# Optimization experiments

Hardware: AMD Instinct MI355X
Metric: run time of the kernel (lower is better)

Reference implementation:

```python
"""Hybrid decoder trunk, one inference step for two request groups sharing weights.

Each of the DEPTH layers is: x += W_o [GatedDeltaNet(h) ; ChunkGMLP(h)], h = RMSNorm(x)
(parallel head groups reading one combined input projection), then x += SqReLU-MLP(RMSNorm(x)).
A final RMSNorm closes the trunk.

Inputs:
  x_prompt    (BATCH, SEQ, D_MODEL)            new sequences, positions 0..SEQ-1
  x_sample    (DEC_BATCH, DEC_SEQ, D_MODEL)    new tokens at positions PAST_LEN..PAST_LEN+DEC_SEQ-1
  state_delta (DEPTH, DEC_BATCH, H_A, DK, DV)  gated-delta recurrent matrix per layer/head
  state_conv  (DEPTH, DEC_BATCH, CONV_W-1, QKV_DIM) last pre-conv q/k/v rows per layer
  weights (leading DEPTH axis where per-layer)
Outputs (tuple):
  y_prompt              (BATCH, SEQ, D_MODEL)
  y_sample              (DEC_BATCH, DEC_SEQ, D_MODEL)
  new_delta_prompt      (DEPTH, BATCH, H_A, DK, DV)
  new_conv_prompt       (DEPTH, BATCH, CONV_W-1, QKV_DIM)
  new_delta_sample      (DEPTH, DEC_BATCH, H_A, DK, DV)
  new_conv_sample       (DEPTH, DEC_BATCH, CONV_W-1, QKV_DIM)
  new_gmlp_v_sample     (DEPTH, DEC_BATCH, DEC_SEQ, W_B)  normalised v rows of the new gMLP chunk
"""
import math
import jax, jax.numpy as jnp
from jax import lax

D_MODEL = 1024
BATCH = 8
SEQ = 2048
DEPTH = 4
DEC_BATCH = 128
DEC_SEQ = 1

MIX_W = D_MODEL
H_A = D_MODEL // 256
DK = 128
DV = 128
W_A = H_A * DV
QKV_DIM = 2 * H_A * DK + H_A * DV
CONV_W = 4
DN_CHUNK = 64
W_B = MIX_W - W_A
H_B = 4
DH_B = W_B // H_B
GM_CHUNK = 128
D_FF = 4 * D_MODEL
OFF_G = QKV_DIM
OFF_A = OFF_G + W_A
OFF_B = OFF_A + H_A
OFF_U = OFF_B + H_A
OFF_V = OFF_U + W_B
PROJ_DIM = OFF_V + W_B
EPS = 1e-6


def rmsnorm(x, g):
    xf = x.astype(jnp.float32)
    y = xf * lax.rsqrt(jnp.mean(xf * xf, axis=-1, keepdims=True) + EPS)
    return (y * g.astype(jnp.float32)).astype(x.dtype)


def l2norm(x):
    return x * lax.rsqrt(jnp.sum(x * x, axis=-1, keepdims=True) + EPS)


def causal_conv(x, buf, w):
    L = x.shape[1]
    xp = jnp.concatenate([buf.astype(x.dtype), x], axis=1)
    y = xp[:, 0:L] * w[0]
    for j in range(1, CONV_W):
        y = y + xp[:, j:j + L] * w[j]
    return y, xp[:, L:]


def gated_delta_chunked(q, k, v, gdec, beta, S0):
    B, L, H, _ = q.shape
    C = DN_CHUNK
    N = L // C
    q = q.reshape(B, N, C, H, DK)
    k = k.reshape(B, N, C, H, DK)
    v = v.reshape(B, N, C, H, DV)
    beta = beta.reshape(B, N, C, H)
    gc = jnp.cumsum(gdec.reshape(B, N, C, H), axis=2)
    gct = jnp.swapaxes(gc, 2, 3)
    idx = jnp.arange(C)
    lower = idx[:, None] >= idx[None, :]
    strict = idx[:, None] > idx[None, :]
    diff = gct[..., :, None] - gct[..., None, :]
    decay = jnp.where(lower, jnp.exp(jnp.where(lower, diff, 0.0)), 0.0)
    k_beta = k * beta[..., None]
    v_beta = v * beta[..., None]
    kk = jnp.einsum('bnihd,bnjhd->bnhij', k_beta, k) * decay
    eye = jnp.eye(C, dtype=jnp.float32)
    A = eye + jnp.where(strict, kk, 0.0)
    T = lax.linalg.triangular_solve(A, jnp.broadcast_to(eye, A.shape), left_side=True,
                                    lower=True, unit_diagonal=True)
    u = jnp.einsum('bnhij,bnjhd->bnhid', T, v_beta)
    w = jnp.einsum('bnhij,bnjhd->bnhid', T, k_beta * jnp.exp(gc)[..., None])
    qk = jnp.einsum('bnihd,bnjhd->bnhij', q, k) * decay

    def step(S, inp):
        q_n, k_n, u_n, w_n, qk_n, g_n = inp
        v_new = u_n - jnp.einsum('bhid,bhde->bhie', w_n, S)
        o = (jnp.einsum('bihd,bhde->bhie', q_n, S) * jnp.exp(g_n)[..., None]
             + jnp.einsum('bhij,bhje->bhie', qk_n, v_new))
        g_last = g_n[..., -1]
        k_dec = k_n * jnp.swapaxes(jnp.exp(g_last[..., None] - g_n), 1, 2)[..., None]
        S = S * jnp.exp(g_last)[..., None, None] + jnp.einsum('bihd,bhie->bhde', k_dec, v_new)
        return S, o

    xs = (jnp.moveaxis(q, 1, 0), jnp.moveaxis(k, 1, 0), jnp.moveaxis(u, 1, 0),
          jnp.moveaxis(w, 1, 0), jnp.moveaxis(qk, 1, 0), jnp.moveaxis(gct, 1, 0))
    S, o = lax.scan(step, S0, xs)
    o = jnp.transpose(o, (1, 0, 3, 2, 4)).reshape(B, L, H, DV)
    return o, S


def gated_delta_recurrent(q, k, v, gdec, beta, S0):
    def step(S, inp):
        q_t, k_t, v_t, g_t, b_t = inp
        S = S * jnp.exp(g_t)[..., None, None]
        kv = jnp.einsum('bhd,bhde->bhe', k_t, S)
        delta = (v_t - kv) * b_t[..., None]
        S = S + jnp.einsum('bhd,bhe->bhde', k_t, delta)
        o = jnp.einsum('bhd,bhde->bhe', q_t, S)
        return S, o

    xs = (jnp.moveaxis(q, 1, 0), jnp.moveaxis(k, 1, 0), jnp.moveaxis(v, 1, 0),
          jnp.moveaxis(gdec, 1, 0), jnp.moveaxis(beta, 1, 0))
    S, o = lax.scan(step, S0, xs)
    return jnp.moveaxis(o, 0, 1), S


def spatial_gate(u, vb, w_s, b_s):
    B, L, _ = u.shape
    c = min(L, GM_CHUNK)
    idx = jnp.arange(c)
    wm = jnp.where(idx[:, None] >= idx[None, :], w_s[:, :c, :c], 0.0).astype(vb.dtype)
    vc = vb.reshape(B, L // c, c, H_B, DH_B)
    s = jnp.einsum('hij,bnjhd->bnihd', wm, vc) + jnp.swapaxes(b_s[:, :c], 0, 1)[:, :, None].astype(vb.dtype)
    return u * s.reshape(B, L, W_B)


def mixer(h, conv_buf, S0, w_in, conv_w, A_log, dt_bias, o_norm_g, v_norm_g, w_s, b_s, w_o, chunked):
    B, L, _ = h.shape
    p = h @ w_in
    qkv, new_buf = causal_conv(p[..., :QKV_DIM], conv_buf, conv_w)
    qkv = jax.nn.silu(qkv).astype(jnp.float32)
    q = l2norm(qkv[..., :H_A * DK].reshape(B, L, H_A, DK)) * (DK ** -0.5)
    k = l2norm(qkv[..., H_A * DK:2 * H_A * DK].reshape(B, L, H_A, DK))
    v = qkv[..., 2 * H_A * DK:].reshape(B, L, H_A, DV)
    a = p[..., OFF_A:OFF_B].astype(jnp.float32)
    bl = p[..., OFF_B:OFF_U].astype(jnp.float32)
    gdec = -jnp.exp(A_log.astype(jnp.float32)) * jax.nn.softplus(a + dt_bias.astype(jnp.float32))
    beta = jax.nn.sigmoid(bl)
    S0f = S0.astype(jnp.float32)
    if chunked:
        o, S = gated_delta_chunked(q, k, v, gdec, beta, S0f)
    else:
        o, S = gated_delta_recurrent(q, k, v, gdec, beta, S0f)
    gate = p[..., OFF_G:OFF_A].astype(jnp.float32).reshape(B, L, H_A, DV)
    o_a = (rmsnorm(o, o_norm_g) * jax.nn.silu(gate)).reshape(B, L, W_A).astype(h.dtype)
    u = p[..., OFF_U:OFF_V]
    vb = rmsnorm(p[..., OFF_V:], v_norm_g)
    o_b = spatial_gate(u, vb, w_s, b_s)
    y = jnp.concatenate([o_a, o_b], axis=-1) @ w_o
    return y, new_buf, S.astype(S0.dtype), vb


def ffn(h, w_up, w_down):
    return jnp.square(jax.nn.relu(h @ w_up)) @ w_down


def setup_inputs(seed: int = 0) -> dict:
    key = jax.random.key(seed)
    ks = jax.random.split(key, 20)
    f32 = jnp.float32

    def nrm(k, shape, scale):
        return jax.random.normal(k, shape, f32) * scale

    dt = jnp.exp(jax.random.uniform(ks[8], (DEPTH, H_A), f32, math.log(1e-3), math.log(1e-1)))
    return {
        'x_prompt': nrm(ks[0], (BATCH, SEQ, D_MODEL), 1.0),
        'x_sample': nrm(ks[1], (DEC_BATCH, DEC_SEQ, D_MODEL), 1.0),
        'state_delta': nrm(ks[2], (DEPTH, DEC_BATCH, H_A, DK, DV), 0.05),
        'state_conv': nrm(ks[3], (DEPTH, DEC_BATCH, CONV_W - 1, QKV_DIM), 1.0),
        'norm_mix_g': 1.0 + nrm(ks[4], (DEPTH, D_MODEL), 0.05),
        'w_in': nrm(ks[5], (DEPTH, D_MODEL, PROJ_DIM), D_MODEL ** -0.5),
        'conv_w': nrm(ks[6], (DEPTH, CONV_W, QKV_DIM), CONV_W ** -0.5),
        'A_log': jnp.log(jax.random.uniform(ks[7], (DEPTH, H_A), f32, 1.0, 16.0)),
        'dt_bias': dt + jnp.log(-jnp.expm1(-dt)),
        'o_norm_g': 1.0 + nrm(ks[9], (DEPTH, DV), 0.05),
        'v_norm_g': 1.0 + nrm(ks[10], (DEPTH, W_B), 0.05),
        'w_s': nrm(ks[11], (DEPTH, H_B, GM_CHUNK, GM_CHUNK), GM_CHUNK ** -0.5),
        'b_s': 1.0 + nrm(ks[12], (DEPTH, H_B, GM_CHUNK), 0.1),
        'w_o': nrm(ks[13], (DEPTH, MIX_W, D_MODEL), MIX_W ** -0.5),
        'norm_ffn_g': 1.0 + nrm(ks[14], (DEPTH, D_MODEL), 0.05),
        'w_up': nrm(ks[15], (DEPTH, D_MODEL, D_FF), D_MODEL ** -0.5),
        'w_down': nrm(ks[16], (DEPTH, D_FF, D_MODEL), D_FF ** -0.5),
        'norm_f_g': 1.0 + nrm(ks[17], (D_MODEL,), 0.05),
    }


def reference(x_prompt, x_sample, state_delta, state_conv, norm_mix_g, w_in, conv_w, A_log,
              dt_bias, o_norm_g, v_norm_g, w_s, b_s, w_o, norm_ffn_g, w_up, w_down, norm_f_g):
    xp, xs = x_prompt, x_sample
    conv0 = jnp.zeros((xp.shape[0], CONV_W - 1, QKV_DIM), xp.dtype)
    S0p = jnp.zeros((xp.shape[0], H_A, DK, DV), state_delta.dtype)
    dp_list, cp_list, ds_list, cs_list, vs_list = [], [], [], [], []
    for l in range(DEPTH):
        lp = (w_in[l], conv_w[l], A_log[l], dt_bias[l], o_norm_g[l], v_norm_g[l], w_s[l], b_s[l], w_o[l])
        yp, cp, Sp, _ = mixer(rmsnorm(xp, norm_mix_g[l]), conv0, S0p, *lp, chunked=True)
        ys, cs, Ss, vrows = mixer(rmsnorm(xs, norm_mix_g[l]), state_conv[l], state_delta[l], *lp, chunked=False)
        xp = xp + yp
        xs = xs + ys
        xp = xp + ffn(rmsnorm(xp, norm_ffn_g[l]), w_up[l], w_down[l])
        xs = xs + ffn(rmsnorm(xs, norm_ffn_g[l]), w_up[l], w_down[l])
        dp_list.append(Sp)
        cp_list.append(cp)
        ds_list.append(Ss)
        cs_list.append(cs)
        vs_list.append(vrows)
    y_prompt = rmsnorm(xp, norm_f_g)
    y_sample = rmsnorm(xs, norm_f_g)
    new_delta_prompt = jnp.stack(dp_list)
    new_conv_prompt = jnp.stack(cp_list)
    new_delta_sample = jnp.stack(ds_list)
    new_conv_sample = jnp.stack(cs_list)
    new_gmlp_v_sample = jnp.stack(vs_list)
    return (y_prompt, y_sample, new_delta_prompt, new_conv_prompt, new_delta_sample, new_conv_sample, new_gmlp_v_sample)
```

## Files before the change

kernel.hip:

```cpp
#include <hip/hip_runtime.h>
#include <hip/hip_cooperative_groups.h>
#include <cstdio>
namespace cg = cooperative_groups;

#define LAS __attribute__((address_space(3)))
#define DI __device__ __forceinline__
typedef unsigned short bf16_t;
typedef short bf16x8 __attribute__((ext_vector_type(8)));
typedef float f32x4 __attribute__((ext_vector_type(4)));
typedef float f32x2 __attribute__((ext_vector_type(2)));
typedef float f32x16 __attribute__((ext_vector_type(16)));
typedef unsigned u32x4 __attribute__((ext_vector_type(4)));
typedef unsigned u32x2 __attribute__((ext_vector_type(2)));
typedef __bf16 bf2_t __attribute__((ext_vector_type(2)));

#ifndef SUBSEL
#define SUBSEL -1
#endif
#define SUB(x) (SUBSEL < 0 || SUBSEL == (x))
#ifndef SUBSEL2
#define SUBSEL2 -1
#endif
#define SUB2(x) (SUBSEL2 < 0 || SUBSEL2 == (x))
constexpr int DM = 1024, NBATCH = 8, SEQ = 2048, MP = NBATCH * SEQ, DEPTH = 4, SBATCH = 128;
constexpr int NH = 4, QKV = 1536, NP = 3072, PROJ = 3080, FF = 4096, NPS = 3088;
constexpr float EPS = 1e-6f;
constexpr int IMG_BYTES = 55296;
constexpr int LDS_BYTES = 150528;
constexpr size_t O_YP = 0, O_YS = 16777216, O_DP = 16908288, O_CP = 19005440, O_DS = 19152896, O_CS = 52707328, O_VS = 55066624;
// ... 18 lines not shown
constexpr size_t WS_EG = WS_BETA + (size_t)MP * 4 * 4;
constexpr size_t WS_IMG = WS_EG + 4096;
constexpr size_t WS_UIMG = WS_IMG + (size_t)1024 * IMG_BYTES;
constexpr size_t WS_AMIX = WS_UIMG + (size_t)1024 * 32768;
constexpr size_t WS_XS = WS_AMIX + (size_t)MP * DM * 2;
constexpr size_t WS_PS = WS_XS + (size_t)SBATCH * DM * 4;
constexpr size_t WS_QS = WS_PS + (size_t)SBATCH * NPS * 4;
constexpr size_t WS_KS = WS_QS + (size_t)SBATCH * 512 * 4;
constexpr size_t WS_VS = WS_KS + (size_t)SBATCH * 512 * 4;
constexpr size_t WS_GS = WS_VS + (size_t)SBATCH * 512 * 4;
constexpr size_t WS_BS = WS_GS + (size_t)SBATCH * 4 * 4;
constexpr size_t WS_AMIXS = WS_BS + (size_t)SBATCH * 4 * 4;
constexpr size_t WS_HS = WS_AMIXS + (size_t)SBATCH * DM * 4;
constexpr size_t WS_XP = WS_HS + (size_t)SBATCH * FF * 4;
constexpr size_t WS_VSS = WS_XP + (size_t)4 * SBATCH * DM * 4;
constexpr size_t WS_END = WS_VSS + (size_t)MP * 8 * 4;
static_assert(WS_QN + 2 * (size_t)MP * 512 * 2 == WS_KNT, "union");
static_assert(WS_END <= (size_t)536870912, "workspace");

DI unsigned pk2(float lo, float hi) { f32x2 v = {lo, hi}; return __builtin_bit_cast(unsigned, __builtin_convertvector(v, bf2_t)); }
DI float bflo(unsigned w) { return __uint_as_float(w << 16); }
DI float bfhi(unsigned w) { return __uint_as_float(w & 0xffff0000u); }
DI float bf2f(bf16_t b) { return __uint_as_float(((unsigned)b) << 16); }
DI bf16_t f2bf(float f) { return (bf16_t)(pk2(f, 0.f) & 0xffffu); }
DI float xlane(float v, int srclane) { return __builtin_bit_cast(float, __builtin_amdgcn_ds_bpermute(srclane << 2, __builtin_bit_cast(int, v))); }
DI float wave_sum(float v, int lane) {
#pragma unroll
    for (int o = 1; o < 64; o <<= 1) v += xlane(v, lane ^ o);
    return v;
}
DI float silu_f(float x) { return x * __builtin_amdgcn_rcpf(1.f + __expf(-x)); }
// ... 138 lines not shown
#pragma unroll
                for (int bj = 0; bj < 2; ++bj) { f32x4 v0 = acc[ai][bj][m][0] * rs, v1 = acc[ai][bj][m][1] * rs;
                    if (act) {
#pragma unroll
                        for (int j = 0; j < 4; ++j) { const float a = fmaxf(v0[j], 0.f), b = fmaxf(v1[j], 0.f); v0[j] = a * a; v1[j] = b * b; } }
                    if (og != nullptr && (u.pn == 6 || u.pn == 7)) { const float* gp = og + ((col0 + bj * HALF) & 127); const f32x4 g0 = *(const f32x4*)gp, g1 = *(const f32x4*)(gp + 4);
#pragma unroll
                        for (int j = 0; j < 4; ++j) { v0[j] = silu_f(v0[j]) * g0[j]; v1[j] = silu_f(v1[j]) * g1[j]; } }
                    u32x4 w; w.x = pk2(v0[0], v0[1]); w.y = pk2(v0[2], v0[3]); w.z = pk2(v1[0], v1[1]); w.w = pk2(v1[2], v1[3]);
                    *(u32x4*)(rowp + bj * HALF) = w;
                    vs += (v0[0] * v0[0] + v0[1] * v0[1]) + (v0[2] * v0[2] + v0[3] * v0[3]) + (v1[0] * v1[0] + v1[1] * v1[1]) + (v1[2] * v1[2] + v1[3] * v1[3]); }
                if (vss != nullptr && u.pn >= 10) { { const int ln = fq * 16 + fr; vs += xlane(vs, ln ^ 16); vs += xlane(vs, ln ^ 32); } if (fq == 0) vss[(size_t)row * 8 + (u.pn - 10) * 4 + wc] = vs; } }
    }
};
struct EpiResid {
    const float* base; float* out; bf16_t* xb; float* ssq;
    DI void operator()(const f32x4 (&acc)[2][2][4][2], const Unit& u, int wr, int wc, int fr, int fq) const {
        const int row0 = u.pm * BM + wr * 64 + fr, col0 = u.pn * BM + wc * 32 + 8 * fq;
#pragma unroll
        for (int ai = 0; ai < 2; ++ai)
#pragma unroll
            for (int m = 0; m < 4; ++m) { const int row = row0 + ai * HALF + m * 16; const size_t off = (size_t)row * DM + col0; float ss = 0.f;
#pragma unroll
                for (int bj = 0; bj < 2; ++bj) {
                    const f32x4 b0 = *(const f32x4*)(base + off + bj * HALF), b1 = *(const f32x4*)(base + off + bj * HALF + 4);
                    const f32x4 o0 = b0 + acc[ai][bj][m][0], o1 = b1 + acc[ai][bj][m][1];
                    *(f32x4*)(out + off + bj * HALF) = o0; *(f32x4*)(out + off + bj * HALF + 4) = o1;
                    u32x4 w; w.x = pk2(o0[0], o0[1]); w.y = pk2(o0[2], o0[3]); w.z = pk2(o1[0], o1[1]); w.w = pk2(o1[2], o1[3]);
                    *(u32x4*)(xb + off + bj * HALF) = w;
                    ss += (o0[0] * o0[0] + o0[1] * o0[1]) + (o0[2] * o0[2] + o0[3] * o0[3]) + (o1[0] * o1[0] + o1[1] * o1[1]) + (o1[2] * o1[2] + o1[3] * o1[3]); }
                { const int ln = fq * 16 + fr; ss += xlane(ss, ln ^ 16); ss += xlane(ss, ln ^ 32); }
                if (fq == 0) ssq[(size_t)row * 16 + u.pn * 4 + wc] = ss;
                asm volatile("" ::: "memory"); }
    }
};
}

struct Args { const float* in[18]; float* out; unsigned char* ws; int ph_lo, ph_hi; };
struct Ctx {
    const float *x_prompt, *x_sample, *state_delta, *state_conv, *norm_mix_g, *w_in, *conv_w, *A_log, *dt_bias, *o_norm_g, *v_norm_g, *w_s, *b_s, *w_o, *norm_ffn_g, *w_up, *w_down, *norm_f_g;
    float* out; unsigned char* ws;
    int lane, wave, gw, ngw;
};
#define WSP(T, off) ((T*)(c.ws + (off)))

DI void transpose_item(const float* W, int K, int N, const float* kscale, bf16_t* WT, bf16_t* WAB, int mode, int item, int nblk, LAS float* scr, int lane) {
    const int kb = item / nblk, nb = item % nblk, k0 = 64 * kb, n0 = 64 * nb;
    const int c4 = lane & 15, rsub = lane >> 4;
    const bool cval = n0 + 4 * c4 + 3 < N;
#pragma unroll 4
    for (int kk = 0; kk < 64; kk += 4) { const int row = kk + rsub;
        f32x4 v = (f32x4){0.f, 0.f, 0.f, 0.f}; if (cval) { v = *(const f32x4*)(W + (size_t)(k0 + row) * N + n0 + 4 * c4); if (kscale) v = v * kscale[k0 + row]; }
        LAS float* p = scr + row * 65 + 4 * c4; p[0] = v.x; p[1] = v.y; p[2] = v.z; p[3] = v.w; }
    asm volatile("s_waitcnt lgkmcnt(0)" ::: "memory");
    const int kc = lane & 7;
#pragma unroll
    for (int it = 0; it < 8; ++it) { const int n = 8 * it + (lane >> 3), ns = n0 + n; const LAS float* s = scr + (8 * kc) * 65 + n;
// ... 27 lines not shown
    for (int i = gt; i < SBATCH * DM; i += ngt) xs[i] = c.x_sample[i];
    bf16_t* wab = WSP(bf16_t, WS_WAB);
    for (int i = gt; i < DEPTH * 8 * DM; i += ngt) { const int l = i / (8 * DM), r = i % (8 * DM); wab[(size_t)l * 16 * DM + 8 * DM + r] = 0; }
    unsigned* wm = WSP(unsigned, WS_WM);
    for (int i = gt; i < DEPTH * 4 * 128 * 64; i += ngt) { const int e = 2 * i, ii = (e >> 7) & 127, jj = e & 127;
        const float a = ii >= jj ? c.w_s[e] : 0.f, b = ii >= jj + 1 ? c.w_s[e + 1] : 0.f; wm[i] = pk2(a, b); }
}

template <int NT, bool NORM, int EPI>
DI void sgemm_block(const Ctx& c, const float* A, int lda, int K, const bf16_t* Bt, int ncg, float* out, int ldo, LAS unsigned char* lds, const bf16_t* Bab) {
    int lane = c.lane; asm volatile("" : "+v"(lane));
    const int wave = c.wave, fr = lane & 15, fq = lane >> 4;
    LAS f32x4* red = (LAS f32x4*)lds;
    LAS float* ssr = (LAS float*)(lds + 8 * NT * 64 * 16);
    const int kw = K / 8, k0 = wave * kw;
    for (int u = blockIdx.x; u < 8 * ncg; u += gridDim.x) {
        const int rt = u & 7, cg = u >> 3;
        const bool abg = (Bab != nullptr) && (cg == ncg - 1);
        const bf16_t* bp = (abg ? Bab : Bt + (size_t)cg * NT * 16 * K) + (size_t)fr * K + k0 + 8 * fq;
        const float* ap = A + (size_t)(rt * 16 + fr) * lda + k0 + 8 * fq;
        f32x4 acc[NT]; float ss = 0.f;
#pragma unroll
        for (int nt = 0; nt < NT; ++nt) acc[nt] = (f32x4){0.f, 0.f, 0.f, 0.f};
#pragma unroll 4
        for (int k = 0; k < kw; k += 32) {
            const f32x4 a0 = *(const f32x4*)(ap + k), a1 = *(const f32x4*)(ap + k + 4);
            if (NORM) ss += (a0.x * a0.x + a0.y * a0.y) + (a0.z * a0.z + a0.w * a0.w) + (a1.x * a1.x + a1.y * a1.y) + (a1.z * a1.z + a1.w * a1.w);
            u32x4 a; a.x = pk2(a0.x, a0.y); a.y = pk2(a0.z, a0.w); a.z = pk2(a1.x, a1.y); a.w = pk2(a1.z, a1.w);
#pragma unroll
            for (int nt = 0; nt < NT; ++nt) if (nt == 0 || !abg) { const bf16x8 bf = *(const bf16x8*)(bp + (size_t)nt * 16 * K + k); acc[nt] = MFMA16(as_bf(a), bf, acc[nt]); }
        }
// ... 19 lines not shown
    }
}
DI void sgemm1(const Ctx& c, int l, LAS unsigned char* lds) {
    sgemm_block<4, true, 0>(c, WSP(float, WS_XS), DM, DM, WSP(bf16_t, WS_WIN) + (size_t)l * NP * DM, 49, WSP(float, WS_PS), NPS, lds, WSP(bf16_t, WS_WAB) + (size_t)l * 16 * DM);
}
DI void sgemm2(const Ctx& c, int l, LAS unsigned char* lds) {
    sgemm_block<2, false, 1>(c, WSP(float, WS_AMIXS), DM, DM, WSP(bf16_t, WS_WO) + (size_t)l * DM * DM, 32, WSP(float, WS_XS), DM, lds, nullptr);
}
DI void sgemm3(const Ctx& c, int l, LAS unsigned char* lds) {
    sgemm_block<4, true, 2>(c, WSP(float, WS_XS), DM, DM, WSP(bf16_t, WS_WUP) + (size_t)l * FF * DM, 64, WSP(float, WS_HS), FF, lds, nullptr);
}
DI void sgemm4(const Ctx& c, int l, LAS unsigned char* lds) {
    sgemm_block<2, false, 1>(c, WSP(float, WS_HS), FF, FF, WSP(bf16_t, WS_WDN) + (size_t)l * DM * FF, 32, WSP(float, WS_XS), DM, lds, nullptr);
}

DI void b0_task_ab(const Ctx& c, int l, int b, int n) {
    const int fr = c.lane & 15, fq = c.lane >> 4, tok0 = b * SEQ + n * 64;
    const bf16_t* ap = WSP(bf16_t, WS_XB16) + (size_t)(tok0 + fr) * DM + 8 * fq;
    const bf16_t* bp = WSP(bf16_t, WS_WAB) + (size_t)l * 16 * DM + (size_t)fr * DM + 8 * fq;
    f32x4 acc[4];
#pragma unroll
    for (int mt = 0; mt < 4; ++mt) acc[mt] = (f32x4){0.f, 0.f, 0.f, 0.f};
#pragma unroll 4
    for (int k = 0; k < DM; k += 32) {
        const bf16x8 bf = *(const bf16x8*)(bp + k);
#pragma unroll
        for (int mt = 0; mt < 4; ++mt) { const bf16x8 a = *(const bf16x8*)(ap + (size_t)mt * 16 * DM + k); acc[mt] = MFMA16(a, bf, acc[mt]); }
    }
    const float* ssq = WSP(float, WS_SSQ) + (size_t)(2 * l) * MP * 16;
    float* gb = WSP(float, WS_G); float* bb = WSP(float, WS_BETA);
    if (fr < 8) { const int hh = fr & 3; const float al = -__expf(c.A_log[l * 4 + hh]), dtb = c.dt_bias[l * 4 + hh];
#pragma unroll
        for (int mt = 0; mt < 4; ++mt)
#pragma unroll
            for (int j = 0; j < 4; ++j) { const int tok = tok0 + 16 * mt + 4 * fq + j; const float v = acc[mt][j] * rsqrtf(ssq_sum(ssq + (size_t)tok * 16) * (1.0f / DM) + EPS);
                if (fr < 4) gb[tok * 4 + hh] = al * softplus_f(v + dtb); else bb[tok * 4 + hh] = sigmoid_f(v); } }
}
constexpr int B0_STRIDE = 272, B0_WAVE_LDS = 18432;
DI void b0_task_conv(const Ctx& c, int l, int b, int n, int s, int hh, LAS unsigned char* wl) {
    int lane = c.lane; asm volatile("" : "+v"(lane));
    const int tok0 = b * SEQ + n * 64, cb = s * 512 + hh * 128, piece = lane & 15;
    const bf16_t* P = WSP(bf16_t, WS_P) + (size_t)tok0 * NP + cb + piece * 8;
#pragma unroll
    for (int k = 0; k < 17; ++k) { const int row = 4 * k + (lane >> 4);
        if (row < 67) { u32x4 v = (u32x4){0u, 0u, 0u, 0u}; if (n > 0 || row >= 3) v = *(const u32x4*)(P + (long)(row - 3) * NP);
            *(LAS u32x4*)(wl + row * B0_STRIDE + piece * 16) = v; } }
    const float* cw = c.conv_w + (size_t)l * 4 * QKV + cb;
    float wv[4][2];
#pragma unroll
    for (int j = 0; j < 4; ++j) { wv[j][0] = cw[j * QKV + lane]; wv[j][1] = cw[j * QKV + 64 + lane]; }
    if (n == 31) {
        float* ocp = c.out + O_CP + ((size_t)(l * NBATCH + b) * 3) * QKV + cb;
#pragma unroll
        for (int t = 0; t < 6; ++t) { const int idx = lane + 64 * t, row = idx >> 7, ch = idx & 127; ocp[(size_t)row * QKV + ch] = bf2f(*(const LAS bf16_t*)(wl + (64 + row) * B0_STRIDE + ch * 2)); } }
    float ss = 0.f;
#pragma unroll
    for (int hf = 0; hf < 2; ++hf)
#pragma unroll 2
    for (int i8 = 0; i8 < 8; ++i8) { const int i = hf * 8 + i8;
        u32x4 rws[4];
#pragma unroll
        for (int j = 0; j < 4; ++j) rws[j] = *(const LAS u32x4*)(wl + (lane + j) * B0_STRIDE + i * 16);
        float y[8];
#pragma unroll
        for (int e = 0; e < 8; ++e) { const int ch = 8 * i + e; float a = 0.f;
#pragma unroll
            for (int j = 0; j < 4; ++j) { const float wsel = wv[j][hf]; const float w = __builtin_bit_cast(float, __builtin_amdgcn_readlane(__builtin_bit_cast(int, wsel), ch & 63));
                const unsigned pw = rws[j][e >> 1]; a += ((e & 1) ? bfhi(pw) : bflo(pw)) * w; }
            y[e] = silu_f(a); ss += y[e] * y[e]; }
        u32x4 w; w.x = pk2(y[0], y[1]); w.y = pk2(y[2], y[3]); w.z = pk2(y[4], y[5]); w.w = pk2(y[6], y[7]);
        *(LAS u32x4*)(wl + (lane + 3) * B0_STRIDE + i * 16) = w;
    }
    const float sc = s == 0 ? rsqrtf(ss + EPS) * 0.08838834764831845f : (s == 1 ? rsqrtf(ss + EPS) : 1.0f);
    const size_t unit = (size_t)((b * 4 + hh) * 32 + n);
    bf16_t* ot = (s == 1 ? WSP(bf16_t, WS_KNT) : WSP(bf16_t, WS_VT)) + unit * 128 * 64 + lane;
#pragma unroll 2
    for (int i = 0; i < 16; ++i) { const u32x4 v = *(const LAS u32x4*)(wl + (lane + 3) * B0_STRIDE + i * 16); u32x4 w;
#pragma unroll
        for (int e = 0; e < 4; ++e) w[e] = pk2(bflo(v[e]) * sc, bfhi(v[e]) * sc);
        if (s < 2) *(LAS u32x4*)(wl + (lane + 3) * B0_STRIDE + i * 16) = w;
        if (s >= 1) {
#pragma unroll
            for (int e = 0; e < 8; ++e) ot[(8 * i + e) * 64] = (bf16_t)((e & 1) ? (w[e >> 1] >> 16) : (w[e >> 1] & 0xffffu)); } }
// ... 35 lines not shown
        float scale = 1.0f;
        if (sh < 8) { const float ssum = wave_sum(y[0] * y[0] + y[1] * y[1], c.lane); scale = rsqrtf(ssum + EPS) * (sh < 4 ? 0.08838834764831845f : 1.0f); }
        float* o = qkvs + (size_t)(sh >> 2) * SBATCH * 512 + (sh & 3) * 128;
        o[c.lane] = y[0] * scale; o[64 + c.lane] = y[1] * scale;
    }
    float pv[8]; float ss = 0.f;
#pragma unroll
    for (int i = 0; i < 8; ++i) { pv[i] = ps[2560 + c.lane + 64 * i]; ss += pv[i] * pv[i]; }
    ss = wave_sum(ss, c.lane); const float rs = rsqrtf(ss * (1.0f / 512.0f) + EPS);
    float* am = WSP(float, WS_AMIXS) + (size_t)bs * DM; float* ovs = c.out + O_VS + (size_t)(l * SBATCH + bs) * 512;
#pragma unroll
    for (int i = 0; i < 8; ++i) { const int ch = c.lane + 64 * i, hb = ch >> 7; const float vb = pv[i] * rs * c.v_norm_g[l * 512 + ch];
        ovs[ch] = vb; am[512 + ch] = ps[2048 + ch] * (c.w_s[(size_t)(l * 4 + hb) * 128 * 128] * vb + c.b_s[(l * 4 + hb) * 128]); }
}
DI void phase_b0(const Ctx& c, int l, LAS unsigned char* lds) {
    constexpr int NPT = 256 * 17;
    LAS unsigned char* wl = lds + c.wave * B0_WAVE_LDS;
    for (int t = c.gw; t < NPT + SBATCH; t += c.ngw) {
        if (t >= NPT) { if (SUB(0)) b0_task_sample(c, l, t - NPT); continue; }
        const int chunk = t / 17, k = t % 17, b = chunk >> 5, n = chunk & 31;
        if (k == 0) { if (SUB(1)) b0_task_ab(c, l, b, n); }
        else if (k >= 13) { if (SUB(2)) b0_task_vb(c, l, b, n, k - 13, wl); }
        else { if (SUB(3)) b0_task_conv(c, l, b, n, (k - 1) >> 2, (k - 1) & 3, wl); }
    }
}

DI void b1_prep(const Ctx& c, int l, int unit, LAS unsigned char* wl, LAS float* sg, LAS float* sb) {
    int lane = c.lane; asm volatile("" : "+v"(lane));
    const int r = lane & 31, h = lane >> 5;
    const int n = unit & 31, bh = unit >> 5, hh = bh & 3, b = bh >> 2, tok0 = b * SEQ + n * 64;
    const float bt = WSP(float, WS_BETA)[(tok0 + lane) * 4 + hh];
    float gc = WSP(float, WS_G)[(tok0 + lane) * 4 + hh];
#pragma unroll
    for (int o = 1; o < 64; o <<= 1) { const float t = xlane(gc, lane - o); if (lane >= o) gc += t; }
    sg[lane] = gc; sb[lane] = bt;
    const float glast = __builtin_bit_cast(float, __builtin_amdgcn_readlane(__builtin_bit_cast(int, gc), 63));
    if (lane == 0) WSP(float, WS_EG)[unit] = __expf(glast);
    unsigned char* img = c.ws + WS_IMG + (size_t)unit * IMG_BYTES;
// ... 327 lines not shown
    const f32x2 v2 = *(const f32x2*)(v + e2);
    const f32x2 delta = (v2 - kv * eg) * beta;
    f32x2 oo = {0.f, 0.f};
#pragma unroll
    for (int d0 = 0; d0 < 128; d0 += 32) { f32x2 sv[32];
#pragma unroll
        for (int j = 0; j < 32; ++j) sv[j] = *(const f32x2*)(S0 + (d0 + j) * 128);
#pragma unroll
        for (int j = 0; j < 32; ++j) { const int dd = d0 + j; const f32x2 sn = sv[j] * eg + delta * rdlane(dd < 64 ? k0 : k1, dd & 63); oo += sn * rdlane(dd < 64 ? q0 : q1, dd & 63); *(f32x2*)(S1 + dd * 128) = sn; } }
    const float ss = wave_sum(oo.x * oo.x + oo.y * oo.y, lane); const float rs = rsqrtf(ss * (1.0f / 128.0f) + EPS);
    const float* ps = WSP(float, WS_PS) + (size_t)bs * NPS + 1536 + hh * 128 + e2; float* am = WSP(float, WS_AMIXS) + (size_t)bs * DM + hh * 128 + e2;
    const float* og = c.o_norm_g + l * 128 + e2;
    am[0] = oo.x * rs * og[0] * silu_f(ps[0]); am[1] = oo.y * rs * og[1] * silu_f(ps[1]);
}
DI void phase_scan(const Ctx& c, int l, LAS unsigned char* lds) {
    if (blockIdx.x < 32) { if (SUB(0)) scan_block(c, l, blockIdx.x, lds); return; }
    const int w0 = (blockIdx.x - 32) * 8 + c.wave, nw = (gridDim.x - 32) * 8;
    for (int u = w0; u < SBATCH * 4; u += nw) { if (SUB(1)) sample_recurrent(c, l, u); }
}

DI void phase_final(const Ctx& c) {
    for (int m = c.gw; m < MP + SBATCH; m += c.ngw) {
        const float* src = m < MP ? WSP(float, WS_XBUF) + (size_t)m * DM : WSP(float, WS_XS) + (size_t)(m - MP) * DM;
        float* dst = m < MP ? c.out + O_YP + (size_t)m * DM : c.out + O_YS + (size_t)(m - MP) * DM;
        const f32x4* xr = (const f32x4*)src + c.lane; const f32x4* gr = (const f32x4*)c.norm_f_g + c.lane; f32x4 v[4]; float s = 0.f;
#pragma unroll
        for (int j = 0; j < 4; ++j) { v[j] = xr[64 * j];
            s += (v[j].x * v[j].x + v[j].y * v[j].y) + (v[j].z * v[j].z + v[j].w * v[j].w); }
        const float rs = rsqrtf(wave_sum(s, c.lane) * (1.0f / DM) + EPS);
#pragma unroll
        for (int j = 0; j < 4; ++j) ((f32x4*)dst + c.lane)[64 * j] = v[j] * rs * gr[64 * j];
    }
}

#define XB_TMO      128
#define XB_XCNT(j)  (256  + 64 * (j))
#define XB_XSUB(j)  (1280 + 64 * (j))
#define XB_XGEN(j)  (2304 + 64 * (j))
#define XB_TOP      3328
#define XB_TOPGEN   3392
#define XCD_BAR_WORDS 3456
#define XB_SPIN_CAP (1u << 18)

// ... 58 lines not shown
#ifndef ONLY
#define ONLY -1
#endif
#ifndef REPMASK
#define REPMASK 0
#endif
#define EN(x) (ONLY < 0 || ONLY == (x))
__global__ void __launch_bounds__(512, 2) hymba_fwd(Args args) {
    extern __shared__ __attribute__((aligned(16))) unsigned char lds_raw[];
    LAS unsigned char* lds = (LAS unsigned char*)lds_raw;
    cg::grid_group grid = cg::this_grid();
    Ctx c;
    c.x_prompt = args.in[0]; c.x_sample = args.in[1]; c.state_delta = args.in[2]; c.state_conv = args.in[3]; c.norm_mix_g = args.in[4]; c.w_in = args.in[5]; c.conv_w = args.in[6];
    c.A_log = args.in[7]; c.dt_bias = args.in[8]; c.o_norm_g = args.in[9]; c.v_norm_g = args.in[10]; c.w_s = args.in[11]; c.b_s = args.in[12]; c.w_o = args.in[13]; c.norm_ffn_g = args.in[14];
    c.w_up = args.in[15]; c.w_down = args.in[16]; c.norm_f_g = args.in[17]; c.out = args.out; c.ws = args.ws;
    c.lane = threadIdx.x & 63; c.wave = __builtin_amdgcn_readfirstlane(threadIdx.x >> 6); c.gw = blockIdx.x * 8 + c.wave; c.ngw = gridDim.x * 8;
    const int G = gridDim.x;
    volatile LAS unsigned* bst = (volatile LAS unsigned*)(lds + LDS_BYTES - 16);
    if (threadIdx.x < 2) bst[threadIdx.x] = 0u;
    __syncthreads();
    XcdBarrier xbar = xcd_barrier_post((unsigned*)args.ws, bst);
    grid.sync();
    for (int step = 2 * args.ph_lo; step < 2 * args.ph_hi; ++step) {
        const int ph = step >> 1;
        const int ptype = ph == 0 ? 0 : (ph == 29 ? 8 : 1 + (ph - 1) % 7);
        if ((step & 1) && !((REPMASK >> ptype) & 1)) continue;
        { int tl = threadIdx.x; asm volatile("" : "+v"(tl)); c.lane = tl & 63; unsigned char* wsp = args.ws; asm volatile("" : "+s"(wsp)); c.ws = wsp; float* op = args.out; asm volatile("" : "+s"(op)); c.out = op; }
        if (step & 1) __syncthreads();
        if (ph == 0) { if (EN(0)) phase_prologue(c, lds); }
        else if (ph == 29) { if (EN(8)) phase_final(c); }
        else {
            const int l = (ph - 1) / 7, s = (ph - 1) % 7;
            float* ssq = WSP(float, WS_SSQ);
            if (s == 0) { if (EN(1)) { sgemm1(c, l, lds); if ((REPMASK >> 10) & 1) sgemm1(c, l, lds);
                pg8::Gemm g{WSP(bf16_t, WS_XB16), WSP(bf16_t, WS_WIN) + (size_t)l * NP * DM, MP, NP, DM}; pg8::StaticOrder S; S.init(MP, NP, G, blockIdx.x);
                pg8::EpiScaleBf16 E{WSP(bf16_t, WS_P), NP, ssq + (size_t)(2 * l) * MP * 16, 0, WSP(float, WS_VSS), c.o_norm_g + l * 128}; pg8::gemm_phase(lds, g, S, E); } }
            else if (s == 1) { if (EN(2)) phase_b0(c, l, lds); }
            else if (s == 2) { if (EN(3)) phase_b1(c, l, lds); }
            else if (s == 3) { if (EN(4)) phase_scan(c, l, lds); if ((REPMASK >> 12) & 1) { __syncthreads(); if (blockIdx.x < 32) scan_block(c, l, blockIdx.x, lds); } if ((REPMASK >> 13) & 1) { if (blockIdx.x >= 32) { const int w0 = (blockIdx.x - 32) * 8 + c.wave, nw = (gridDim.x - 32) * 8; for (int u = w0; u < SBATCH * 4; u += nw) sample_recurrent(c, l, u); } } }
            else if (s == 4) { if (EN(5)) { if (!(step & 1)) sgemm2(c, l, lds);
                pg8::Gemm g{WSP(bf16_t, WS_AMIX), WSP(bf16_t, WS_WO) + (size_t)l * DM * DM, MP, DM, DM}; pg8::StaticOrder S; S.init(MP, DM, G, blockIdx.x);
                pg8::EpiResid E{l == 0 ? c.x_prompt : WSP(float, WS_XBUF), (step & 1) ? WSP(float, WS_IMG) : WSP(float, WS_XBUF), (step & 1) ? WSP(bf16_t, WS_KNT) : WSP(bf16_t, WS_XB16), (step & 1) ? WSP(float, WS_VBT) : ssq + (size_t)(2 * l + 1) * MP * 16}; pg8::gemm_phase(lds, g, S, E); } }
            else if (s == 5) { if (EN(6)) { sgemm3(c, l, lds); if ((REPMASK >> 11) & 1) sgemm3(c, l, lds);
                pg8::Gemm g{WSP(bf16_t, WS_XB16), WSP(bf16_t, WS_WUP) + (size_t)l * FF * DM, MP, FF, DM}; pg8::StaticOrder S; S.init(MP, FF, G, blockIdx.x);
                pg8::EpiScaleBf16 E{WSP(bf16_t, WS_UNION), FF, ssq + (size_t)(2 * l + 1) * MP * 16, 1, nullptr, nullptr}; pg8::gemm_phase(lds, g, S, E); } }
            else { if (EN(7)) { if (!(step & 1)) sgemm4(c, l, lds);
                pg8::Gemm g{WSP(bf16_t, WS_UNION), WSP(bf16_t, WS_WDN) + (size_t)l * DM * FF, MP, DM, FF}; pg8::StaticOrder S; S.init(MP, DM, G, blockIdx.x);
                pg8::EpiResid E{WSP(float, WS_XBUF), (step & 1) ? WSP(float, WS_IMG) : WSP(float, WS_XBUF), (step & 1) ? WSP(bf16_t, WS_KNT) : WSP(bf16_t, WS_XB16), (step & 1) ? WSP(float, WS_VBT) : ssq + (size_t)(2 * l + 2) * MP * 16}; pg8::gemm_phase(lds, g, S, E); } }
        }
        if (!(step & 1) && ((REPMASK >> ptype) & 1)) continue;
        if ((REPMASK >> 9) & 1) { if (ph + 1 < args.ph_hi) xcd_barrier(xbar); }
        if (ph + 1 < args.ph_hi) {
            xcd_barrier(xbar);
        }
    }
}

extern "C" void kernel_launch(void* const* d_in, const int* in_sizes, int n_in, void* d_out, int out_size, void* d_ws, size_t ws_size, hipStream_t stream) {
    static int grid = 0;
    if (grid == 0) {
        int dev = 0, cus = 0, per_cu = 0;
        (void)hipGetDevice(&dev); (void)hipDeviceGetAttribute(&cus, hipDeviceAttributeMultiprocessorCount, dev);
        if (hipFuncSetAttribute((const void*)hymba_fwd, hipFuncAttributeMaxDynamicSharedMemorySize, LDS_BYTES) != hipSuccess) fprintf(stderr, "kernel_launch: hipFuncSetAttribute failed\n");
// ... 14 lines not shown
```

Baseline: 3.352 ms.

## Keep prompt residual in bf16, split gate GEMM across waves, dot2 conv

The prompt residual stream no longer keeps an fp32 copy. Residual epilogues read and write only the bf16 buffer, and the final RMSNorm reads bf16 rows, which removes fp32 loads and stores in two GEMM epilogues per layer at some cost in accuracy. The a/b gate projection moves from one wave per chunk to a block-wide K-split with an LDS reduction. The causal conv now loads weights with scalar loads and uses v_dot2c bf16 instructions. Block index and grid size are cached in the context so they can be reused across phases.

```diff
diff --git a/kernel.hip b/kernel.hip
--- a/kernel.hip
+++ b/kernel.hip
@@ -13,6 +13,7 @@
 typedef unsigned u32x4 __attribute__((ext_vector_type(4)));
 typedef unsigned u32x2 __attribute__((ext_vector_type(2)));
 typedef __bf16 bf2_t __attribute__((ext_vector_type(2)));
+typedef unsigned u32x8 __attribute__((ext_vector_type(8)));
 
 #ifndef SUBSEL
 #define SUBSEL -1
@@ -61,7 +62,8 @@
 constexpr size_t WS_HS = WS_AMIXS + (size_t)SBATCH * DM * 4;
 constexpr size_t WS_XP = WS_HS + (size_t)SBATCH * FF * 4;
 constexpr size_t WS_VSS = WS_XP + (size_t)4 * SBATCH * DM * 4;
-constexpr size_t WS_END = WS_VSS + (size_t)MP * 8 * 4;
+constexpr size_t WS_CWP = WS_VSS + (size_t)MP * 8 * 4;
+constexpr size_t WS_END = WS_CWP + (size_t)DEPTH * 4 * QKV * 4;
 static_assert(WS_QN + 2 * (size_t)MP * 512 * 2 == WS_KNT, "union");
 static_assert(WS_END <= (size_t)536870912, "workspace");
 
@@ -230,7 +232,7 @@
     }
 };
 struct EpiResid {
-    const float* base; float* out; bf16_t* xb; float* ssq;
+    bf16_t* xb; float* ssq;
     DI void operator()(const f32x4 (&acc)[2][2][4][2], const Unit& u, int wr, int wc, int fr, int fq) const {
         const int row0 = u.pm * BM + wr * 64 + fr, col0 = u.pn * BM + wc * 32 + 8 * fq;
 #pragma unroll
@@ -239,9 +241,8 @@
             for (int m = 0; m < 4; ++m) { const int row = row0 + ai * HALF + m * 16; const size_t off = (size_t)row * DM + col0; float ss = 0.f;
 #pragma unroll
                 for (int bj = 0; bj < 2; ++bj) {
-                    const f32x4 b0 = *(const f32x4*)(base + off + bj * HALF), b1 = *(const f32x4*)(base + off + bj * HALF + 4);
-                    const f32x4 o0 = b0 + acc[ai][bj][m][0], o1 = b1 + acc[ai][bj][m][1];
-                    *(f32x4*)(out + off + bj * HALF) = o0; *(f32x4*)(out + off + bj * HALF + 4) = o1;
+                    const u32x4 b = *(const u32x4*)(xb + off + bj * HALF);
+                    const f32x4 o0 = (f32x4){bflo(b.x), bfhi(b.x), bflo(b.y), bfhi(b.y)} + acc[ai][bj][m][0], o1 = (f32x4){bflo(b.z), bfhi(b.z), bflo(b.w), bfhi(b.w)} + acc[ai][bj][m][1];
                     u32x4 w; w.x = pk2(o0[0], o0[1]); w.y = pk2(o0[2], o0[3]); w.z = pk2(o1[0], o1[1]); w.w = pk2(o1[2], o1[3]);
                     *(u32x4*)(xb + off + bj * HALF) = w;
                     ss += (o0[0] * o0[0] + o0[1] * o0[1]) + (o0[2] * o0[2] + o0[3] * o0[3]) + (o1[0] * o1[0] + o1[1] * o1[1]) + (o1[2] * o1[2] + o1[3] * o1[3]); }
@@ -256,7 +257,7 @@
 struct Ctx {
     const float *x_prompt, *x_sample, *state_delta, *state_conv, *norm_mix_g, *w_in, *conv_w, *A_log, *dt_bias, *o_norm_g, *v_norm_g, *w_s, *b_s, *w_o, *norm_ffn_g, *w_up, *w_down, *norm_f_g;
     float* out; unsigned char* ws;
-    int lane, wave, gw, ngw;
+    int lane, wave, gw, ngw, bx, nb;
 };
 #define WSP(T, off) ((T*)(c.ws + (off)))
 
@@ -314,7 +315,7 @@
     LAS f32x4* red = (LAS f32x4*)lds;
     LAS float* ssr = (LAS float*)(lds + 8 * NT * 64 * 16);
     const int kw = K / 8, k0 = wave * kw;
-    for (int u = blockIdx.x; u < 8 * ncg; u += gridDim.x) {
+    for (int u = c.bx; u < 8 * ncg; u += c.nb) {
         const int rt = u & 7, cg = u >> 3;
         const bool abg = (Bab != nullptr) && (cg == ncg - 1);
         const bf16_t* bp = (abg ? Bab : Bt + (size_t)cg * NT * 16 * K) + (size_t)fr * K + k0 + 8 * fq;
@@ -364,28 +365,37 @@
     sgemm_block<2, false, 1>(c, WSP(float, WS_HS), FF, FF, WSP(bf16_t, WS_WDN) + (size_t)l * DM * FF, 32, WSP(float, WS_XS), DM, lds, nullptr);
 }
 
-DI void b0_task_ab(const Ctx& c, int l, int b, int n) {
-    const int fr = c.lane & 15, fq = c.lane >> 4, tok0 = b * SEQ + n * 64;
-    const bf16_t* ap = WSP(bf16_t, WS_XB16) + (size_t)(tok0 + fr) * DM + 8 * fq;
-    const bf16_t* bp = WSP(bf16_t, WS_WAB) + (size_t)l * 16 * DM + (size_t)fr * DM + 8 * fq;
+DI void b0_block_ab(const Ctx& c, int l, int chunk, LAS unsigned char* lds) {
+    int lane = c.lane; asm volatile("" : "+v"(lane));
+    const int wave = c.wave, fr = lane & 15, fq = lane >> 4, tok0 = chunk * 64, k0 = wave * 128;
+    const bf16_t* ap = WSP(bf16_t, WS_XB16) + (size_t)(tok0 + fr) * DM + k0 + 8 * fq;
+    const bf16_t* bp = WSP(bf16_t, WS_WAB) + (size_t)l * 16 * DM + (size_t)fr * DM + k0 + 8 * fq;
     f32x4 acc[4];
 #pragma unroll
     for (int mt = 0; mt < 4; ++mt) acc[mt] = (f32x4){0.f, 0.f, 0.f, 0.f};
-#pragma unroll 4
-    for (int k = 0; k < DM; k += 32) {
+#pragma unroll
+    for (int k = 0; k < 128; k += 32) {
         const bf16x8 bf = *(const bf16x8*)(bp + k);
 #pragma unroll
         for (int mt = 0; mt < 4; ++mt) { const bf16x8 a = *(const bf16x8*)(ap + (size_t)mt * 16 * DM + k); acc[mt] = MFMA16(a, bf, acc[mt]); }
     }
-    const float* ssq = WSP(float, WS_SSQ) + (size_t)(2 * l) * MP * 16;
-    float* gb = WSP(float, WS_G); float* bb = WSP(float, WS_BETA);
-    if (fr < 8) { const int hh = fr & 3; const float al = -__expf(c.A_log[l * 4 + hh]), dtb = c.dt_bias[l * 4 + hh];
-#pragma unroll
-        for (int mt = 0; mt < 4; ++mt)
-#pragma unroll
-            for (int j = 0; j < 4; ++j) { const int tok = tok0 + 16 * mt + 4 * fq + j; const float v = acc[mt][j] * rsqrtf(ssq_sum(ssq + (size_t)tok * 16) * (1.0f / DM) + EPS);
-                if (fr < 4) gb[tok * 4 + hh] = al * softplus_f(v + dtb); else bb[tok * 4 + hh] = sigmoid_f(v); } }
-}
+    LAS f32x4* red = (LAS f32x4*)lds;
+#pragma unroll
+    for (int mt = 0; mt < 4; ++mt) red[(wave * 4 + mt) * 64 + lane] = acc[mt];
+    __syncthreads();
+    if (wave < 4 && fr < 8) { const int mt = wave;
+        f32x4 t = red[mt * 64 + lane];
+#pragma unroll
+        for (int w = 1; w < 8; ++w) t += red[(w * 4 + mt) * 64 + lane];
+        const float* ssq = WSP(float, WS_SSQ) + (size_t)(2 * l) * MP * 16;
+        float* gb = WSP(float, WS_G); float* bb = WSP(float, WS_BETA);
+        const int hh = fr & 3; const float al = -__expf(c.A_log[l * 4 + hh]), dtb = c.dt_bias[l * 4 + hh];
+#pragma unroll
+        for (int j = 0; j < 4; ++j) { const int tok = tok0 + 16 * mt + 4 * fq + j; const float v = t[j] * rsqrtf(ssq_sum(ssq + (size_t)tok * 16) * (1.0f / DM) + EPS);
+            if (fr < 4) gb[tok * 4 + hh] = al * softplus_f(v + dtb); else bb[tok * 4 + hh] = sigmoid_f(v); } }
+    __syncthreads();
+}
+DI float dot2bf(unsigned a, unsigned b, float c) { float r; asm("v_dot2c_f32_bf16 %0, %1, %2" : "=v"(r) : "s"(b), "v"(a), "0"(c)); return r; }
 constexpr int B0_STRIDE = 272, B0_WAVE_LDS = 18432;
 DI void b0_task_conv(const Ctx& c, int l, int b, int n, int s, int hh, LAS unsigned char* wl) {
     int lane = c.lane; asm volatile("" : "+v"(lane));
@@ -395,28 +405,27 @@
     for (int k = 0; k < 17; ++k) { const int row = 4 * k + (lane >> 4);
         if (row < 67) { u32x4 v = (u32x4){0u, 0u, 0u, 0u}; if (n > 0 || row >= 3) v = *(const u32x4*)(P + (long)(row - 3) * NP);
             *(LAS u32x4*)(wl + row * B0_STRIDE + piece * 16) = v; } }
-    const float* cw = c.conv_w + (size_t)l * 4 * QKV + cb;
-    float wv[4][2];
-#pragma unroll
-    for (int j = 0; j < 4; ++j) { wv[j][0] = cw[j * QKV + lane]; wv[j][1] = cw[j * QKV + 64 + lane]; }
+    const unsigned* cwl = (const unsigned*)(c.conv_w + (size_t)l * 4 * QKV + cb);
     if (n == 31) {
         float* ocp = c.out + O_CP + ((size_t)(l * NBATCH + b) * 3) * QKV + cb;
 #pragma unroll
         for (int t = 0; t < 6; ++t) { const int idx = lane + 64 * t, row = idx >> 7, ch = idx & 127; ocp[(size_t)row * QKV + ch] = bf2f(*(const LAS bf16_t*)(wl + (64 + row) * B0_STRIDE + ch * 2)); } }
     float ss = 0.f;
-#pragma unroll
-    for (int hf = 0; hf < 2; ++hf)
-#pragma unroll 2
-    for (int i8 = 0; i8 < 8; ++i8) { const int i = hf * 8 + i8;
+#pragma unroll 1
+    for (int i = 0; i < 16; ++i) {
         u32x4 rws[4];
 #pragma unroll
         for (int j = 0; j < 4; ++j) rws[j] = *(const LAS u32x4*)(wl + (lane + j) * B0_STRIDE + i * 16);
+        u32x8 w0, w1, w2, w3; const unsigned* wp = cwl + 8 * i;
+        asm volatile("s_load_dwordx8 %0, %4, 0x0\n\ts_load_dwordx8 %1, %4, 0x1800\n\ts_load_dwordx8 %2, %4, 0x3000\n\ts_load_dwordx8 %3, %4, 0x4800\n\ts_waitcnt lgkmcnt(0)"
+                     : "=&s"(w0), "=&s"(w1), "=&s"(w2), "=&s"(w3) : "s"(wp) : "memory");
         float y[8];
 #pragma unroll
-        for (int e = 0; e < 8; ++e) { const int ch = 8 * i + e; float a = 0.f;
-#pragma unroll
-            for (int j = 0; j < 4; ++j) { const float wsel = wv[j][hf]; const float w = __builtin_bit_cast(float, __builtin_amdgcn_readlane(__builtin_bit_cast(int, wsel), ch & 63));
-                const unsigned pw = rws[j][e >> 1]; a += ((e & 1) ? bfhi(pw) : bflo(pw)) * w; }
+        for (int e = 0; e < 8; ++e) { float a = 0.f;
+            a = dot2bf(rws[0][e >> 1], (e & 1) ? ((w0[e] + 0x8000u) & 0xffff0000u) : ((w0[e] + 0x8000u) >> 16), a);
+            a = dot2bf(rws[1][e >> 1], (e & 1) ? ((w1[e] + 0x8000u) & 0xffff0000u) : ((w1[e] + 0x8000u) >> 16), a);
+            a = dot2bf(rws[2][e >> 1], (e & 1) ? ((w2[e] + 0x8000u) & 0xffff0000u) : ((w2[e] + 0x8000u) >> 16), a);
+            a = dot2bf(rws[3][e >> 1], (e & 1) ? ((w3[e] + 0x8000u) & 0xffff0000u) : ((w3[e] + 0x8000u) >> 16), a);
             y[e] = silu_f(a); ss += y[e] * y[e]; }
         u32x4 w; w.x = pk2(y[0], y[1]); w.y = pk2(y[2], y[3]); w.z = pk2(y[4], y[5]); w.w = pk2(y[6], y[7]);
         *(LAS u32x4*)(wl + (lane + 3) * B0_STRIDE + i * 16) = w;
@@ -482,14 +491,14 @@
         ovs[ch] = vb; am[512 + ch] = ps[2048 + ch] * (c.w_s[(size_t)(l * 4 + hb) * 128 * 128] * vb + c.b_s[(l * 4 + hb) * 128]); }
 }
 DI void phase_b0(const Ctx& c, int l, LAS unsigned char* lds) {
-    constexpr int NPT = 256 * 17;
+    for (int ch = c.bx; ch < 256; ch += c.nb) b0_block_ab(c, l, ch, lds);
+    constexpr int NPT = 256 * 16;
     LAS unsigned char* wl = lds + c.wave * B0_WAVE_LDS;
     for (int t = c.gw; t < NPT + SBATCH; t += c.ngw) {
         if (t >= NPT) { if (SUB(0)) b0_task_sample(c, l, t - NPT); continue; }
-        const int chunk = t / 17, k = t % 17, b = chunk >> 5, n = chunk & 31;
-        if (k == 0) { if (SUB(1)) b0_task_ab(c, l, b, n); }
-        else if (k >= 13) { if (SUB(2)) b0_task_vb(c, l, b, n, k - 13, wl); }
-        else { if (SUB(3)) b0_task_conv(c, l, b, n, (k - 1) >> 2, (k - 1) & 3, wl); }
+        const int chunk = t >> 4, k = t & 15, b = chunk >> 5, n = chunk & 31;
+        if (k >= 12) { if (SUB(2)) b0_task_vb(c, l, b, n, k - 12, wl); }
+        else { if (SUB(3)) b0_task_conv(c, l, b, n, k >> 2, k & 3, wl); }
     }
 }
 
@@ -847,19 +856,24 @@
     am[0] = oo.x * rs * og[0] * silu_f(ps[0]); am[1] = oo.y * rs * og[1] * silu_f(ps[1]);
 }
 DI void phase_scan(const Ctx& c, int l, LAS unsigned char* lds) {
-    if (blockIdx.x < 32) { if (SUB(0)) scan_block(c, l, blockIdx.x, lds); return; }
-    const int w0 = (blockIdx.x - 32) * 8 + c.wave, nw = (gridDim.x - 32) * 8;
+    if (c.bx < 32) { if (SUB(0)) scan_block(c, l, c.bx, lds); return; }
+    const int w0 = (c.bx - 32) * 8 + c.wave, nw = (c.nb - 32) * 8;
     for (int u = w0; u < SBATCH * 4; u += nw) { if (SUB(1)) sample_recurrent(c, l, u); }
 }
 
 DI void phase_final(const Ctx& c) {
+    const f32x4* gr = (const f32x4*)c.norm_f_g + c.lane;
     for (int m = c.gw; m < MP + SBATCH; m += c.ngw) {
-        const float* src = m < MP ? WSP(float, WS_XBUF) + (size_t)m * DM : WSP(float, WS_XS) + (size_t)(m - MP) * DM;
+        f32x4 v[4]; float s = 0.f;
+        if (m < MP) { const u32x2* xr = (const u32x2*)(WSP(bf16_t, WS_XB16) + (size_t)m * DM) + c.lane;
+#pragma unroll
+            for (int j = 0; j < 4; ++j) { const u32x2 w = xr[64 * j]; v[j] = (f32x4){bflo(w.x), bfhi(w.x), bflo(w.y), bfhi(w.y)}; } }
+        else { const f32x4* xr = (const f32x4*)(WSP(float, WS_XS) + (size_t)(m - MP) * DM) + c.lane;
+#pragma unroll
+            for (int j = 0; j < 4; ++j) v[j] = xr[64 * j]; }
         float* dst = m < MP ? c.out + O_YP + (size_t)m * DM : c.out + O_YS + (size_t)(m - MP) * DM;
-        const f32x4* xr = (const f32x4*)src + c.lane; const f32x4* gr = (const f32x4*)c.norm_f_g + c.lane; f32x4 v[4]; float s = 0.f;
-#pragma unroll
-        for (int j = 0; j < 4; ++j) { v[j] = xr[64 * j];
-            s += (v[j].x * v[j].x + v[j].y * v[j].y) + (v[j].z * v[j].z + v[j].w * v[j].w); }
+#pragma unroll
+        for (int j = 0; j < 4; ++j) s += (v[j].x * v[j].x + v[j].y * v[j].y) + (v[j].z * v[j].z + v[j].w * v[j].w);
         const float rs = rsqrtf(wave_sum(s, c.lane) * (1.0f / DM) + EPS);
 #pragma unroll
         for (int j = 0; j < 4; ++j) ((f32x4*)dst + c.lane)[64 * j] = v[j] * rs * gr[64 * j];
@@ -948,8 +962,7 @@
     c.x_prompt = args.in[0]; c.x_sample = args.in[1]; c.state_delta = args.in[2]; c.state_conv = args.in[3]; c.norm_mix_g = args.in[4]; c.w_in = args.in[5]; c.conv_w = args.in[6];
     c.A_log = args.in[7]; c.dt_bias = args.in[8]; c.o_norm_g = args.in[9]; c.v_norm_g = args.in[10]; c.w_s = args.in[11]; c.b_s = args.in[12]; c.w_o = args.in[13]; c.norm_ffn_g = args.in[14];
     c.w_up = args.in[15]; c.w_down = args.in[16]; c.norm_f_g = args.in[17]; c.out = args.out; c.ws = args.ws;
-    c.lane = threadIdx.x & 63; c.wave = __builtin_amdgcn_readfirstlane(threadIdx.x >> 6); c.gw = blockIdx.x * 8 + c.wave; c.ngw = gridDim.x * 8;
-    const int G = gridDim.x;
+    c.lane = threadIdx.x & 63; c.wave = __builtin_amdgcn_readfirstlane(threadIdx.x >> 6); c.gw = blockIdx.x * 8 + c.wave; c.ngw = gridDim.x * 8; c.bx = blockIdx.x; c.nb = gridDim.x;
     volatile LAS unsigned* bst = (volatile LAS unsigned*)(lds + LDS_BYTES - 16);
     if (threadIdx.x < 2) bst[threadIdx.x] = 0u;
     __syncthreads();
@@ -959,7 +972,7 @@
         const int ph = step >> 1;
         const int ptype = ph == 0 ? 0 : (ph == 29 ? 8 : 1 + (ph - 1) % 7);
         if ((step & 1) && !((REPMASK >> ptype) & 1)) continue;
-        { int tl = threadIdx.x; asm volatile("" : "+v"(tl)); c.lane = tl & 63; unsigned char* wsp = args.ws; asm volatile("" : "+s"(wsp)); c.ws = wsp; float* op = args.out; asm volatile("" : "+s"(op)); c.out = op; }
+        { int tl = threadIdx.x; asm volatile("" : "+v"(tl)); c.lane = tl & 63; int bxo = blockIdx.x, nbo = gridDim.x; asm volatile("" : "+s"(bxo), "+s"(nbo)); c.bx = bxo; c.nb = nbo; c.wave = __builtin_amdgcn_readfirstlane(tl >> 6); c.gw = bxo * 8 + c.wave; c.ngw = nbo * 8; unsigned char* wsp = args.ws; asm volatile("" : "+s"(wsp)); c.ws = wsp; float* op = args.out; asm volatile("" : "+s"(op)); c.out = op; }
         if (step & 1) __syncthreads();
         if (ph == 0) { if (EN(0)) phase_prologue(c, lds); }
         else if (ph == 29) { if (EN(8)) phase_final(c); }
@@ -967,20 +980,20 @@
             const int l = (ph - 1) / 7, s = (ph - 1) % 7;
             float* ssq = WSP(float, WS_SSQ);
             if (s == 0) { if (EN(1)) { sgemm1(c, l, lds); if ((REPMASK >> 10) & 1) sgemm1(c, l, lds);
-                pg8::Gemm g{WSP(bf16_t, WS_XB16), WSP(bf16_t, WS_WIN) + (size_t)l * NP * DM, MP, NP, DM}; pg8::StaticOrder S; S.init(MP, NP, G, blockIdx.x);
+                pg8::Gemm g{WSP(bf16_t, WS_XB16), WSP(bf16_t, WS_WIN) + (size_t)l * NP * DM, MP, NP, DM}; pg8::StaticOrder S; S.init(MP, NP, c.nb, c.bx);
                 pg8::EpiScaleBf16 E{WSP(bf16_t, WS_P), NP, ssq + (size_t)(2 * l) * MP * 16, 0, WSP(float, WS_VSS), c.o_norm_g + l * 128}; pg8::gemm_phase(lds, g, S, E); } }
             else if (s == 1) { if (EN(2)) phase_b0(c, l, lds); }
             else if (s == 2) { if (EN(3)) phase_b1(c, l, lds); }
-            else if (s == 3) { if (EN(4)) phase_scan(c, l, lds); if ((REPMASK >> 12) & 1) { __syncthreads(); if (blockIdx.x < 32) scan_block(c, l, blockIdx.x, lds); } if ((REPMASK >> 13) & 1) { if (blockIdx.x >= 32) { const int w0 = (blockIdx.x - 32) * 8 + c.wave, nw = (gridDim.x - 32) * 8; for (int u = w0; u < SBATCH * 4; u += nw) sample_recurrent(c, l, u); } } }
+            else if (s == 3) { if (EN(4)) phase_scan(c, l, lds); if ((REPMASK >> 12) & 1) { __syncthreads(); if (c.bx < 32) scan_block(c, l, c.bx, lds); } if ((REPMASK >> 13) & 1) { if (c.bx >= 32) { const int w0 = (c.bx - 32) * 8 + c.wave, nw = (c.nb - 32) * 8; for (int u = w0; u < SBATCH * 4; u += nw) sample_recurrent(c, l, u); } } }
             else if (s == 4) { if (EN(5)) { if (!(step & 1)) sgemm2(c, l, lds);
-                pg8::Gemm g{WSP(bf16_t, WS_AMIX), WSP(bf16_t, WS_WO) + (size_t)l * DM * DM, MP, DM, DM}; pg8::StaticOrder S; S.init(MP, DM, G, blockIdx.x);
-                pg8::EpiResid E{l == 0 ? c.x_prompt : WSP(float, WS_XBUF), (step & 1) ? WSP(float, WS_IMG) : WSP(float, WS_XBUF), (step & 1) ? WSP(bf16_t, WS_KNT) : WSP(bf16_t, WS_XB16), (step & 1) ? WSP(float, WS_VBT) : ssq + (size_t)(2 * l + 1) * MP * 16}; pg8::gemm_phase(lds, g, S, E); } }
+                pg8::Gemm g{WSP(bf16_t, WS_AMIX), WSP(bf16_t, WS_WO) + (size_t)l * DM * DM, MP, DM, DM}; pg8::StaticOrder S; S.init(MP, DM, c.nb, c.bx);
+                pg8::EpiResid E{WSP(bf16_t, WS_XB16), ssq + (size_t)(2 * l + 1) * MP * 16}; pg8::gemm_phase(lds, g, S, E); } }
             else if (s == 5) { if (EN(6)) { sgemm3(c, l, lds); if ((REPMASK >> 11) & 1) sgemm3(c, l, lds);
-                pg8::Gemm g{WSP(bf16_t, WS_XB16), WSP(bf16_t, WS_WUP) + (size_t)l * FF * DM, MP, FF, DM}; pg8::StaticOrder S; S.init(MP, FF, G, blockIdx.x);
+                pg8::Gemm g{WSP(bf16_t, WS_XB16), WSP(bf16_t, WS_WUP) + (size_t)l * FF * DM, MP, FF, DM}; pg8::StaticOrder S; S.init(MP, FF, c.nb, c.bx);
                 pg8::EpiScaleBf16 E{WSP(bf16_t, WS_UNION), FF, ssq + (size_t)(2 * l + 1) * MP * 16, 1, nullptr, nullptr}; pg8::gemm_phase(lds, g, S, E); } }
             else { if (EN(7)) { if (!(step & 1)) sgemm4(c, l, lds);
-                pg8::Gemm g{WSP(bf16_t, WS_UNION), WSP(bf16_t, WS_WDN) + (size_t)l * DM * FF, MP, DM, FF}; pg8::StaticOrder S; S.init(MP, DM, G, blockIdx.x);
-                pg8::EpiResid E{WSP(float, WS_XBUF), (step & 1) ? WSP(float, WS_IMG) : WSP(float, WS_XBUF), (step & 1) ? WSP(bf16_t, WS_KNT) : WSP(bf16_t, WS_XB16), (step & 1) ? WSP(float, WS_VBT) : ssq + (size_t)(2 * l + 2) * MP * 16}; pg8::gemm_phase(lds, g, S, E); } }
+                pg8::Gemm g{WSP(bf16_t, WS_UNION), WSP(bf16_t, WS_WDN) + (size_t)l * DM * FF, MP, DM, FF}; pg8::StaticOrder S; S.init(MP, DM, c.nb, c.bx);
+                pg8::EpiResid E{WSP(bf16_t, WS_XB16), ssq + (size_t)(2 * l + 2) * MP * 16}; pg8::gemm_phase(lds, g, S, E); } }
         }
         if (!(step & 1) && ((REPMASK >> ptype) & 1)) continue;
         if ((REPMASK >> 9) & 1) { if (ph + 1 < args.ph_hi) xcd_barrier(xbar); }
```

Result: faster. 3.115 ms (-7.1%).
